# Optimization experiments

Hardware: AMD Instinct MI355X
Metric: run time of the kernel (lower is better)

The kernel has to match this reference:

```python
import jax, jax.numpy as jnp
from jax import lax
import numpy as np

D_MODEL = 1024
BATCH = 16
SEQ = 2048
DEPTH = 1

LRU_WIDTH = 512
LRU_HEADS = 8
LRU_BLOCK = LRU_WIDTH // LRU_HEADS
CONV_WIDTH = 4
LRU_C = 8.0
NSA_Q_HEADS = 8
NSA_KV_HEADS = 2
NSA_GROUP = NSA_Q_HEADS // NSA_KV_HEADS
HEAD_DIM = 64
NSA_WIDTH = NSA_Q_HEADS * HEAD_DIM
KV_WIDTH = NSA_KV_HEADS * HEAD_DIM
CMP_BLOCK = 32
CMP_STRIDE = 16
CMP_HIDDEN = 256
SLC_BLOCK = 64
SLC_TOP_N = 16
N_LOCAL_BLOCKS = 2
WINDOW = 512
WIN_QBLOCK = 128
SLC_QCHUNK = 32
ROPE_THETA = 10000.0
MIX_WIDTH = LRU_WIDTH + NSA_WIDTH
IN_SPLIT_SIZES = (LRU_WIDTH, LRU_WIDTH, NSA_WIDTH, KV_WIDTH, KV_WIDTH, KV_WIDTH, KV_WIDTH,
                  KV_WIDTH, KV_WIDTH, 3 * NSA_Q_HEADS)
IN_COLS = sum(IN_SPLIT_SIZES)
D_FF = 2816
ALPHA = (2.0 * DEPTH) ** 0.25
BETA = (8.0 * DEPTH) ** -0.25
LN_EPS = 1e-5
RMS_EPS = 1e-6
NEG = -1e30


def layer_norm(x, g, b):
    xf = x.astype(jnp.float32)
    mu = jnp.mean(xf, -1, keepdims=True)
    var = jnp.mean(jnp.square(xf - mu), -1, keepdims=True)
    return ((xf - mu) * lax.rsqrt(var + LN_EPS) * g + b).astype(x.dtype)


def rms_norm(x, g):
    xf = x.astype(jnp.float32)
    y = xf * lax.rsqrt(jnp.mean(xf * xf, -1, keepdims=True) + RMS_EPS)
    return (y * g).astype(x.dtype)


def swiglu_ffn(x, w_in, w_out):
    gate, up = jnp.split(x @ w_in, 2, axis=-1)
    return (jax.nn.silu(gate) * up) @ w_out


def rope(x):
    S = x.shape[1]
    half = HEAD_DIM // 2
    inv = ROPE_THETA ** (-jnp.arange(half, dtype=jnp.float32) / half)
    ang = jnp.arange(S, dtype=jnp.float32)[:, None] * inv[None, :]
    cos = jnp.cos(ang)[None, :, None, :]
    sin = jnp.sin(ang)[None, :, None, :]
    x1 = x[..., :half].astype(jnp.float32)
    x2 = x[..., half:].astype(jnp.float32)
    out = jnp.concatenate([x1 * cos - x2 * sin, x2 * cos + x1 * sin], axis=-1)
    return out.astype(x.dtype)


def causal_conv(x, w, b):
    S = x.shape[1]
    xp = jnp.pad(x, ((0, 0), (CONV_WIDTH - 1, 0), (0, 0)))
    y = b
    for j in range(CONV_WIDTH):
        y = y + xp[:, j:j + S] * w[j]
    return y


def rg_lru(x, w_a, b_a, w_x, b_x, lam):
    B, S, C = x.shape
    xh = x.reshape(B, S, LRU_HEADS, LRU_BLOCK)
    r = jax.nn.sigmoid(jnp.einsum('bshi,hij->bshj', xh, w_a) + b_a).reshape(B, S, C)
    i = jax.nn.sigmoid(jnp.einsum('bshi,hij->bshj', xh, w_x) + b_x).reshape(B, S, C)
    log_a = -LRU_C * r.astype(jnp.float32) * jax.nn.softplus(-lam.astype(jnp.float32))
    a = jnp.exp(log_a)
    mult = jnp.sqrt(-jnp.expm1(2.0 * log_a))
    mult = jnp.where(jnp.arange(S)[None, :, None] == 0, 1.0, mult)
    u = mult * (i * x).astype(jnp.float32)

    def combine(c1, c2):
        a1, b1 = c1
        a2, b2 = c2
        return a1 * a2, a2 * b1 + b2

    _, h = lax.associative_scan(combine, (a, u), axis=1)
    return h.astype(x.dtype)


def compress_blocks(k, pe, w1, w2):
    B, S, G, D = k.shape
    n_seg = S // CMP_STRIDE
    r = CMP_BLOCK // CMP_STRIDE
    n_cmp = n_seg - r + 1
    seg = k.reshape(B, n_seg, CMP_STRIDE, G, D)
    blocks = jnp.concatenate([seg[:, j:j + n_cmp] for j in range(r)], axis=2)
    blocks = blocks + pe[:, None, :]
    flat = blocks.transpose(0, 3, 1, 2, 4).reshape(B, G, n_cmp, CMP_BLOCK * D)
    return jax.nn.silu(flat @ w1) @ w2


def cmp_to_slc_overlap(n_cmp, n_blk):
    cs = np.arange(n_cmp) * CMP_STRIDE
    ce = cs + CMP_BLOCK - 1
    ss = np.arange(n_blk) * SLC_BLOCK
    se = ss + SLC_BLOCK - 1
    return ((cs[:, None] <= se[None, :]) & (ce[:, None] >= ss[None, :])).astype(np.float32)


def nsa_attention(q, k_cmp, v_cmp, k_slc, v_slc, k_win, v_win, gate_logits,
                  cmp_pe_k, cmp_w1_k, cmp_w2_k, cmp_pe_v, cmp_w1_v, cmp_w2_v):
    B, S = q.shape[0], q.shape[1]
    G, R, D = NSA_KV_HEADS, NSA_GROUP, HEAD_DIM
    scale = HEAD_DIM ** -0.5
    t = jnp.arange(S)
    qg = q.reshape(B, S, G, R, D).transpose(0, 2, 3, 1, 4)

    kc = compress_blocks(k_cmp, cmp_pe_k, cmp_w1_k, cmp_w2_k)
    vc = compress_blocks(v_cmp, cmp_pe_v, cmp_w1_v, cmp_w2_v)
    n_cmp = kc.shape[2]
    cmp_end = jnp.arange(n_cmp) * CMP_STRIDE + CMP_BLOCK - 1
    cmp_mask = cmp_end[None, :] <= t[:, None]
    s_cmp = jnp.einsum('bgrsd,bgnd->bgrsn', qg, kc).astype(jnp.float32) * scale
    p_cmp = jax.nn.softmax(jnp.where(cmp_mask, s_cmp, NEG), axis=-1)
    p_cmp = p_cmp * cmp_mask.any(-1)[:, None]
    o_cmp = jnp.einsum('bgrsn,bgnd->bgrsd', p_cmp.astype(vc.dtype), vc)

    n_blk = S // SLC_BLOCK
    overlap = jnp.asarray(cmp_to_slc_overlap(n_cmp, n_blk))
    imp = jnp.einsum('bgrsn,nj->bgsj', p_cmp, overlap)
    j = jnp.arange(n_blk)
    blk_valid = (j * SLC_BLOCK)[None, :] <= t[:, None]
    back = (t // SLC_BLOCK)[:, None] - j[None, :]
    forced = (j[None, :] == 0) | ((back >= 0) & (back < N_LOCAL_BLOCKS))
    score = jnp.where(blk_valid, jnp.where(forced, jnp.inf, imp), -jnp.inf)
    n_sel = min(SLC_TOP_N, n_blk)
    top_val, top_idx = lax.top_k(score, n_sel)
    sel_valid = top_val > -jnp.inf

    kb = k_slc.transpose(0, 2, 1, 3).reshape(B, G, n_blk, SLC_BLOCK, D)
    vb = v_slc.transpose(0, 2, 1, 3).reshape(B, G, n_blk, SLC_BLOCK, D)
    n_chunk = S // SLC_QCHUNK
    n_keys = n_sel * SLC_BLOCK
    q_ch = jnp.moveaxis(qg.reshape(B, G, R, n_chunk, SLC_QCHUNK, D), 3, 0)
    i_ch = jnp.moveaxis(top_idx.reshape(B, G, n_chunk, SLC_QCHUNK, n_sel), 2, 0)
    m_ch = jnp.moveaxis(sel_valid.reshape(B, G, n_chunk, SLC_QCHUNK, n_sel), 2, 0)
    starts = jnp.arange(n_chunk) * SLC_QCHUNK
    b_ix = jnp.arange(B)[:, None, None, None]
    g_ix = jnp.arange(G)[None, :, None, None]
    offs = jnp.arange(SLC_BLOCK)

    def sel_chunk(args):
        qc, ic, mc, c0 = args
        kg = kb[b_ix, g_ix, ic].reshape(B, G, SLC_QCHUNK, n_keys, D)
        vg = vb[b_ix, g_ix, ic].reshape(B, G, SLC_QCHUNK, n_keys, D)
        kpos = (ic[..., None] * SLC_BLOCK + offs).reshape(B, G, SLC_QCHUNK, n_keys)
        kval = jnp.broadcast_to(mc[..., None], mc.shape + (SLC_BLOCK,)).reshape(B, G, SLC_QCHUNK, n_keys)
        tq = c0 + jnp.arange(SLC_QCHUNK)
        mask = kval & (kpos <= tq[None, None, :, None])
        s = jnp.einsum('bgrtd,bgtkd->bgrtk', qc, kg).astype(jnp.float32) * scale
        p = jax.nn.softmax(jnp.where(mask[:, :, None], s, NEG), axis=-1)
        return jnp.einsum('bgrtk,bgtkd->bgrtd', p.astype(vg.dtype), vg)

    o_slc = lax.map(sel_chunk, (q_ch, i_ch, m_ch, starts))
    o_slc = jnp.moveaxis(o_slc, 0, 3).reshape(B, G, R, S, D)

    span = WINDOW + WIN_QBLOCK
    n_wb = S // WIN_QBLOCK
    pad = ((0, 0), (0, 0), (WINDOW, 0), (0, 0))
    kw = jnp.pad(k_win.transpose(0, 2, 1, 3), pad)
    vw = jnp.pad(v_win.transpose(0, 2, 1, 3), pad)
    q_wb = jnp.moveaxis(qg.reshape(B, G, R, n_wb, WIN_QBLOCK, D), 3, 0)

    def win_block(args):
        qb, i = args
        s0 = i * WIN_QBLOCK
        kk = lax.dynamic_slice_in_dim(kw, s0, span, axis=2)
        vv = lax.dynamic_slice_in_dim(vw, s0, span, axis=2)
        tq = s0 + jnp.arange(WIN_QBLOCK)
        kp = s0 - WINDOW + jnp.arange(span)
        diff = tq[:, None] - kp[None, :]
        mask = (diff >= 0) & (diff < WINDOW) & (kp >= 0)[None, :]
        s = jnp.einsum('bgrtd,bgkd->bgrtk', qb, kk).astype(jnp.float32) * scale
        p = jax.nn.softmax(jnp.where(mask, s, NEG), axis=-1)
        return jnp.einsum('bgrtk,bgkd->bgrtd', p.astype(vv.dtype), vv)

    o_win = lax.map(win_block, (q_wb, jnp.arange(n_wb)))
    o_win = jnp.moveaxis(o_win, 0, 3).reshape(B, G, R, S, D)

    g = jax.nn.sigmoid(gate_logits.reshape(B, S, G, R, 3).transpose(0, 2, 3, 1, 4))
    o = g[..., 0:1] * o_cmp + g[..., 1:2] * o_slc + g[..., 2:3] * o_win
    return o.transpose(0, 3, 1, 2, 4).reshape(B, S, NSA_WIDTH)


def hybrid_mixer(x, w_in, conv_w, conv_b, lru_w_a, lru_b_a, lru_w_x, lru_b_x, lru_lam,
                 cmp_pe_k, cmp_w1_k, cmp_w2_k, cmp_pe_v, cmp_w1_v, cmp_w2_v,
                 gn_lru, gn_nsa, w_out):
    B, S, _ = x.shape
    proj = x @ w_in
    cuts = np.cumsum(IN_SPLIT_SIZES)[:-1].tolist()
    (lru_x, lru_gate, q, k_cmp, v_cmp, k_slc, v_slc, k_win, v_win,
     gate_logits) = jnp.split(proj, cuts, axis=-1)

    h = rg_lru(causal_conv(lru_x, conv_w, conv_b), lru_w_a, lru_b_a, lru_w_x, lru_b_x, lru_lam)
    y_lru = h * jax.nn.gelu(lru_gate)

    def heads(a, n):
        return a.reshape(B, S, n, HEAD_DIM)
    y_nsa = nsa_attention(rope(heads(q, NSA_Q_HEADS)),
                          rope(heads(k_cmp, NSA_KV_HEADS)), heads(v_cmp, NSA_KV_HEADS),
                          rope(heads(k_slc, NSA_KV_HEADS)), heads(v_slc, NSA_KV_HEADS),
                          rope(heads(k_win, NSA_KV_HEADS)), heads(v_win, NSA_KV_HEADS),
                          gate_logits, cmp_pe_k, cmp_w1_k, cmp_w2_k, cmp_pe_v, cmp_w1_v, cmp_w2_v)

    y = jnp.concatenate([rms_norm(y_lru, gn_lru), rms_norm(y_nsa, gn_nsa)], axis=-1)
    return y @ w_out


def setup_inputs(seed: int = 0) -> dict:
    key = jax.random.key(seed)
    ks = jax.random.split(key, 32)
    f32 = jnp.float32
    L = DEPTH

    def nrm(k, shape, scale):
        return jax.random.normal(k, shape, f32) * scale

    u = jax.random.uniform(ks[12], (L, LRU_WIDTH), f32, 0.9, 0.999)
# ... rest of the reference not shown
```

## Files before the change

### kernel.hip

```cpp
#include <hip/hip_runtime.h>
#include <hip/hip_cooperative_groups.h>
#include <cstdio>
#include <cstdint>
namespace cg = cooperative_groups;

#define LAS __attribute__((address_space(3)))
typedef unsigned short bf16_t;
typedef short bf16x8 __attribute__((ext_vector_type(8)));
typedef short s16x4 __attribute__((ext_vector_type(4)));
typedef float f32x4 __attribute__((ext_vector_type(4)));
typedef float f32x16 __attribute__((ext_vector_type(16)));
typedef unsigned u32x4 __attribute__((ext_vector_type(4)));
typedef unsigned u32x2 __attribute__((ext_vector_type(2)));
typedef float f32x2_t __attribute__((ext_vector_type(2)));
typedef __bf16 bf16x2_t __attribute__((ext_vector_type(2)));

constexpr int DM = 1024, NBATCH = 16, SEQ = 2048, MTOK = NBATCH * SEQ;
constexpr int DFF = 2816, NFF2 = 5632, INCOLS = 2328, NPROJ = 2560;
constexpr float ALPHA = 1.189207115002721f;
constexpr float LN_EPS = 1e-5f, RMS_EPS = 1e-6f;
constexpr float L2E = 1.4426950408889634f;

constexpr size_t MiB = 1u << 20;
constexpr size_t WS_W1A = 2 * MiB, WS_W1B = 14 * MiB, WS_WMI = 20 * MiB, WS_WMO = 26 * MiB, WS_W2A = 28 * MiB, WS_W2B = 40 * MiB;
// ... 281 lines not shown
            *(u32x4*)(WT + (size_t)dn * K + k0 + 8 * c) = o;
        }
    }
    LDS_WAIT(); asm volatile("" ::: "memory");
}

__device__ __forceinline__ void p_prologue(Frame& F) {
    LAS float* scr = (LAS float*)(F.lds + F.wave * 16384);
    const int gw = F.bid * NWAVES + F.wave, NGW = F.G * NWAVES;
    bf16_t* W1A = (bf16_t*)(F.ws + WS_W1A); bf16_t* W1B = (bf16_t*)(F.ws + WS_W1B); bf16_t* WMI = (bf16_t*)(F.ws + WS_WMI); bf16_t* WMO = (bf16_t*)(F.ws + WS_WMO);
    bf16_t* W2A = (bf16_t*)(F.ws + WS_W2A); bf16_t* W2B = (bf16_t*)(F.ws + WS_W2B); bf16_t* WC1 = (bf16_t*)(F.ws + WS_WC1);
    constexpr int I_A = (DM / 64) * (NFF2 / 32), I_B = (DFF / 64) * (DM / 32), I_MI = (DM / 64) * ((INCOLS + 31) / 32), I_MO = (DM / 64) * (DM / 32), I_C = (2048 / 64) * (256 / 32);
    constexpr int NITEMS = 2 * I_A + 2 * I_B + I_MI + I_MO + 2 * I_C;
    for (int it = gw; it < NITEMS; it += NGW) {
        int r = it;
        if (r < I_A) { tr_item<1, false>(INP(1), DM, NFF2, W1A, scr, r, F.lane); continue; } r -= I_A;
        if (r < I_A) { tr_item<1, false>(INP(24), DM, NFF2, W2A, scr, r, F.lane); continue; } r -= I_A;
        if (r < I_B) { tr_item<0, false>(INP(2), DFF, DM, W1B, scr, r, F.lane); continue; } r -= I_B;
        if (r < I_B) { tr_item<0, false>(INP(25), DFF, DM, W2B, scr, r, F.lane); continue; } r -= I_B;
        if (r < I_MI) { tr_item<2, false>(INP(5), DM, INCOLS, WMI, scr, r, F.lane); continue; } r -= I_MI;
        if (r < I_MO) { tr_item<0, false>(INP(21), DM, DM, WMO, scr, r, F.lane); continue; } r -= I_MO;
        if (r < I_C) { tr_item<0, true>(INP(14), 2048, 256, WC1, scr, r, F.lane); continue; } r -= I_C;
        tr_item<0, false>(INP(17), 2048, 256, WC1 + (size_t)256 * 2048, scr, r, F.lane);
    }
    const int gt = F.bid * NTHREADS + F.tid, NGT = F.G * NTHREADS;
    { u32x4* z = (u32x4*)(WMI + (size_t)INCOLS * DM); const int nz = (NPROJ - INCOLS) * DM / 8;
      for (int i = gt; i < nz; i += NGT) z[i] = (u32x4){0u, 0u, 0u, 0u}; }
    { float* R = (float*)(F.ws + WS_ROPE);
      for (int i = gt; i < 2048 * 32; i += NGT) {
          const int t = i >> 5, k = i & 31;
          const float inv = __builtin_amdgcn_exp2f(-(float)k * 0.41524101186092029f);
          const float ang = (float)t * inv;
          const float kk = rintf(ang * 0.15915494309189535f);
          float rr = fmaf(-kk, 6.28318548202514648f, ang); rr = fmaf(-kk, -1.74845553e-7f, rr);
          const float fr = rr * 0.15915494309189535f;
          R[2 * i] = __builtin_amdgcn_cosf(fr); R[2 * i + 1] = __builtin_amdgcn_sinf(fr);
      } }
    { const float* x = INP(0); bf16_t* XB = (bf16_t*)(F.ws + WS_AB);
      for (int m = 2 * gw; m < MTOK; m += 2 * NGW) {
          const f32x4* xr = (const f32x4*)(x + (size_t)m * DM) + F.lane; u32x2* o = (u32x2*)(XB + (size_t)m * DM) + F.lane;
          f32x4 v[8];
#pragma unroll
          for (int j = 0; j < 8; ++j) v[j] = xr[64 * j];
#pragma unroll
          for (int j = 0; j < 8; ++j) o[64 * j] = (u32x2){pk2(v[j][0], v[j][1]), pk2(v[j][2], v[j][3])};
      } }
    if (F.bid < 64) {
        __syncthreads();
        const int wsel = F.bid >> 5, nb0 = (F.bid & 31) * 8;
        const float* pe = INP(wsel == 0 ? 13 : 16); const float* w1 = INP(wsel == 0 ? 14 : 17);
        float acc8[8];
#pragma unroll
        for (int e = 0; e < 8; ++e) acc8[e] = 0.f;
#pragma unroll
        for (int r4 = 0; r4 < 4; ++r4) {
            const int kk = F.tid * 4 + r4; const float pv = pe[kk];
            const f32x4 a = *(const f32x4*)(w1 + (size_t)kk * 256 + nb0), b = *(const f32x4*)(w1 + (size_t)kk * 256 + nb0 + 4);
            acc8[0] += pv * a[0]; acc8[1] += pv * a[1]; acc8[2] += pv * a[2]; acc8[3] += pv * a[3]; acc8[4] += pv * b[0]; acc8[5] += pv * b[1]; acc8[6] += pv * b[2]; acc8[7] += pv * b[3];
        }
        LAS float* red = (LAS float*)F.lds;
#pragma unroll
        for (int e = 0; e < 8; ++e) { const float sv = wave_sum(acc8[e]); if (F.lane == 0) red[F.wave * 8 + e] = sv; }
        __syncthreads();
        if (F.tid < 8) { float t = 0.f;
#pragma unroll
            for (int wv = 0; wv < 8; ++wv) t += red[wv * 8 + F.tid];
            ((float*)(F.ws + WS_CBIAS))[wsel * 256 + nb0 + F.tid] = t; }
        __syncthreads();
    }
}

template <bool OUT_F32>
__device__ __forceinline__ void p_layernorm(Frame& F, const bf16_t* Z, const float* g, const float* bta, bf16_t* OB, float* OF) {
    const int gw = F.bid * NWAVES + F.wave, NGW = F.G * NWAVES;
    float gv[16], bv[16];
#pragma unroll
    for (int e = 0; e < 16; ++e) { gv[e] = g[16 * F.lane + e]; bv[e] = bta[16 * F.lane + e]; }
    for (int m = 2 * gw; m < MTOK; m += 2 * NGW) {
        u32x4 raw[2][2];
#pragma unroll
        for (int rr = 0; rr < 2; ++rr) { const u32x4* zr = (const u32x4*)(Z + (size_t)(m + rr) * DM + 16 * F.lane); raw[rr][0] = zr[0]; raw[rr][1] = zr[1]; }
#pragma unroll
        for (int rr = 0; rr < 2; ++rr) {
            float v[16];
            const u32x4 a = raw[rr][0], b = raw[rr][1];
            v[0] = bflo(a.x); v[1] = bfhi(a.x); v[2] = bflo(a.y); v[3] = bfhi(a.y); v[4] = bflo(a.z); v[5] = bfhi(a.z); v[6] = bflo(a.w); v[7] = bfhi(a.w);
            v[8] = bflo(b.x); v[9] = bfhi(b.x); v[10] = bflo(b.y); v[11] = bfhi(b.y); v[12] = bflo(b.z); v[13] = bfhi(b.z); v[14] = bflo(b.w); v[15] = bfhi(b.w);
            float s = 0.f;
#pragma unroll
            for (int e = 0; e < 16; ++e) s += v[e];
            const float mean = wave_sum(s) * (1.f / DM); float s2 = 0.f;
#pragma unroll
            for (int e = 0; e < 16; ++e) { v[e] -= mean; s2 += v[e] * v[e]; }
            const float rstd = 1.f / sqrtf(wave_sum(s2) * (1.f / DM) + LN_EPS);
#pragma unroll
            for (int e = 0; e < 16; ++e) v[e] = v[e] * rstd * gv[e] + bv[e];
            if (OUT_F32) {
                f32x4* o = (f32x4*)(OF + (size_t)(m + rr) * DM + 16 * F.lane);
                o[0] = (f32x4){v[0], v[1], v[2], v[3]}; o[1] = (f32x4){v[4], v[5], v[6], v[7]}; o[2] = (f32x4){v[8], v[9], v[10], v[11]}; o[3] = (f32x4){v[12], v[13], v[14], v[15]};
            } else {
                u32x4* o = (u32x4*)(OB + (size_t)(m + rr) * DM + 16 * F.lane);
                u32x4 oa, ob; oa.x = pk2(v[0], v[1]); oa.y = pk2(v[2], v[3]); oa.z = pk2(v[4], v[5]); oa.w = pk2(v[6], v[7]);
                ob.x = pk2(v[8], v[9]); ob.y = pk2(v[10], v[11]); ob.z = pk2(v[12], v[13]); ob.w = pk2(v[14], v[15]);
                o[0] = oa; o[1] = ob;
            }
        }
    }
}

__device__ __forceinline__ void p_rmsnorm(Frame& F, bf16_t* Y, const float* gl, const float* gn) {
    const int gw = F.bid * NWAVES + F.wave, NGW = F.G * NWAVES;
    const float* gp = (F.lane < 32) ? (gl + 16 * F.lane) : (gn + 16 * (F.lane - 32));
    float gvv[16];
#pragma unroll
    for (int e = 0; e < 16; ++e) gvv[e] = gp[e];
    for (int m = gw; m < MTOK; m += NGW) {
        u32x4* yr = (u32x4*)(Y + (size_t)m * DM + 16 * F.lane);
        const u32x4 a = yr[0], b = yr[1];
        float v[16];
        v[0] = bflo(a.x); v[1] = bfhi(a.x); v[2] = bflo(a.y); v[3] = bfhi(a.y); v[4] = bflo(a.z); v[5] = bfhi(a.z); v[6] = bflo(a.w); v[7] = bfhi(a.w);
        v[8] = bflo(b.x); v[9] = bfhi(b.x); v[10] = bflo(b.y); v[11] = bfhi(b.y); v[12] = bflo(b.z); v[13] = bfhi(b.z); v[14] = bflo(b.w); v[15] = bfhi(b.w);
        float s = 0.f;
#pragma unroll
        for (int e = 0; e < 16; ++e) s += v[e] * v[e];
#pragma unroll
        for (int o = 1; o < 32; o <<= 1) s += __shfl_xor(s, o);
        const float r = 1.f / sqrtf(s * (1.f / 512.f) + RMS_EPS);
#pragma unroll
        for (int e = 0; e < 16; ++e) v[e] = v[e] * r * gvv[e];
        u32x4 oa, ob; oa.x = pk2(v[0], v[1]); oa.y = pk2(v[2], v[3]); oa.z = pk2(v[4], v[5]); oa.w = pk2(v[6], v[7]);
        ob.x = pk2(v[8], v[9]); ob.y = pk2(v[10], v[11]); ob.z = pk2(v[12], v[13]); ob.w = pk2(v[14], v[15]);
        yr[0] = oa; yr[1] = ob;
    }
}

__device__ __forceinline__ void p_kcvc(Frame& F) {
    const int gw = F.bid * NWAVES + F.wave, NGW = F.G * NWAVES;
    const bf16_t* HID = (const bf16_t*)(F.ws + WS_HID); bf16_t* KC = (bf16_t*)(F.ws + WS_KC); bf16_t* VCT = (bf16_t*)(F.ws + WS_VCT);
    for (int it = gw; it < 2 * 4096; it += NGW) {
        const int which = it >> 12, row = it & 4095, d = F.lane;
        const float* w2 = INP(which == 0 ? 15 : 18);
        const u32x4* hr = (const u32x4*)(HID + ((size_t)which * 4096 + row) * 256);
        float s = 0.f;
        for (int j8 = 0; j8 < 32; ++j8) {
            const u32x4 h = hr[j8]; const float* wp = w2 + (size_t)(8 * j8) * 64 + d;
            s += bflo(h.x) * wp[0] + bfhi(h.x) * wp[64] + bflo(h.y) * wp[128] + bfhi(h.y) * wp[192] + bflo(h.z) * wp[256] + bfhi(h.z) * wp[320] + bflo(h.w) * wp[384] + bfhi(h.w) * wp[448];
        }
        const unsigned hb = pk2(s, 0.f) & 0xffffu;
        if (which == 0) KC[(size_t)row * 64 + rope_d(d)] = (bf16_t)hb;
        else { const int bg = row >> 7, n = row & 127; VCT[((size_t)bg * 64 + d) * 128 + n] = (bf16_t)hb; }
    }
}

constexpr int LR_XBF = 0, LR_XF = 18432, LR_AS = 34816, LR_US = 51200, LR_WT = 67584, LR_SEGP = 76800, LR_SEGH = 78848, LR_CARRY = 80896;
__device__ __forceinline__ void lru_unit(Frame& F, int u) {
    const int b = u >> 4, h = (u >> 1) & 7, jh = u & 1;
    const int tid = F.tid, lane = F.lane, w = F.wave, quad = lane >> 4, l16 = lane & 15;
    const bf16_t* PROJ = (const bf16_t*)(F.ws + WS_ACT); bf16_t* Y = (bf16_t*)(F.ws + WS_Y);
    LAS unsigned char* lds = F.lds;
    LAS float* XF = (LAS float*)(lds + LR_XF); LAS float* AS = (LAS float*)(lds + LR_AS); LAS float* US = (LAS float*)(lds + LR_US);
    LAS float* SEGP = (LAS float*)(lds + LR_SEGP); LAS float* SEGH = (LAS float*)(lds + LR_SEGH); LAS float* CARRY = (LAS float*)(lds + LR_CARRY);
    LAS bf16_t* WT = (LAS bf16_t*)(lds + LR_WT);
    __syncthreads();
    for (int idx = tid; idx < 2 * 32 * 64; idx += NTHREADS) {
        const int gsel = idx >> 11, rem = idx & 2047, i = rem >> 5, j = rem & 31;
        const float* wsrc = INP(gsel == 0 ? 8 : 10);
        const float v = wsrc[((size_t)(h * 64 + i)) * 64 + 32 * jh + j];
        WT[(gsel * 32 + j) * 72 + i] = (bf16_t)(pk2(v, 0.f) & 0xffffu);
    }
    if (tid < 32) CARRY[tid] = 0.f;
    float ba[2], bx[2], c8[2];
#pragma unroll
    for (int nt = 0; nt < 2; ++nt) { const int c = 64 * h + 32 * jh + nt * 16 + l16; ba[nt] = INP(9)[c]; bx[nt] = INP(11)[c]; c8[nt] = 8.0f * log1pf(expf(-INP(12)[c])); }
    const int ca0 = 8 * (tid & 7);
    float cw[4][8], cb[8];
#pragma unroll
    for (int e = 0; e < 8; ++e) { cb[e] = INP(7)[64 * h + ca0 + e];
#pragma unroll
        for (int jt = 0; jt < 4; ++jt) cw[jt][e] = INP(6)[jt * 512 + 64 * h + ca0 + e]; }
    __syncthreads();
    for (int tb = 0; tb < 16; ++tb) {
        const int t0 = tb * 128;
#pragma unroll
        for (int half = 0; half < 2; ++half) {
            const int tt = (tid >> 3) + 64 * half, t = t0 + tt;
            float a[8];
#pragma unroll
            for (int e = 0; e < 8; ++e) a[e] = cb[e];
#pragma unroll
            for (int jt = 0; jt < 4; ++jt) {
                const int ts = t - 3 + jt;
                if (ts >= 0) {
                    const u32x4 raw = *(const u32x4*)(PROJ + ((size_t)(b * 2048 + ts)) * NPROJ + 64 * h + ca0);
                    a[0] += cw[jt][0] * bflo(raw.x); a[1] += cw[jt][1] * bfhi(raw.x); a[2] += cw[jt][2] * bflo(raw.y); a[3] += cw[jt][3] * bfhi(raw.y);
                    a[4] += cw[jt][4] * bflo(raw.z); a[5] += cw[jt][5] * bfhi(raw.z); a[6] += cw[jt][6] * bflo(raw.w); a[7] += cw[jt][7] * bfhi(raw.w);
                }
            }
            u32x4 pw; pw.x = pk2(a[0], a[1]); pw.y = pk2(a[2], a[3]); pw.z = pk2(a[4], a[5]); pw.w = pk2(a[6], a[7]);
            *(LAS u32x4*)(lds + LR_XBF + tt * 144 + ca0 * 2) = pw;
            if ((ca0 >> 5) == jh) {
                LAS f32x4* xf = (LAS f32x4*)(XF + tt * 32 + (ca0 & 31));
                xf[0] = (f32x4){a[0], a[1], a[2], a[3]}; xf[1] = (f32x4){a[4], a[5], a[6], a[7]};
            }
        }
        __syncthreads();
        {
            bf16x8 af[2];
#pragma unroll
            for (int s = 0; s < 2; ++s) af[s] = *(const LAS bf16x8*)(lds + LR_XBF + (16 * w + l16) * 144 + (s * 32 + quad * 8) * 2);
            f32x4 acc[2][2];
#pragma unroll
            for (int gsel = 0; gsel < 2; ++gsel)
#pragma unroll
                for (int nt = 0; nt < 2; ++nt) {
                    f32x4 c = {0.f, 0.f, 0.f, 0.f};
#pragma unroll
                    for (int s = 0; s < 2; ++s) { const bf16x8 bfr = *(const LAS bf16x8*)(lds + LR_WT + ((gsel * 32 + nt * 16 + l16) * 72 + s * 32 + quad * 8) * 2); c = __builtin_amdgcn_mfma_f32_16x16x32_bf16(af[s], bfr, c, 0, 0, 0); }
                    acc[gsel][nt] = c;
                }
#pragma unroll
            for (int nt = 0; nt < 2; ++nt)
#pragma unroll
                for (int j = 0; j < 4; ++j) {
                    const int tt = 16 * w + quad * 4 + j, ch = nt * 16 + l16;
                    const float r = fsigmoid(acc[0][nt][j] + ba[nt]), ig = fsigmoid(acc[1][nt][j] + bx[nt]);
                    const float la = -c8[nt] * r, av = expf(la);
                    const float mult = (t0 + tt == 0) ? 1.0f : sqrtf(-expm1f(2.0f * la));
                    AS[tt * 32 + ch] = av; US[tt * 32 + ch] = mult * ig * XF[tt * 32 + ch];
                }
        }
        __syncthreads();
        {
            const int ch = tid & 31, seg = tid >> 5;
            float P = 1.f, Hh = 0.f;
#pragma unroll
            for (int s = 0; s < 8; ++s) { const int ix = (seg * 8 + s) * 32 + ch; const float a = AS[ix]; Hh = a * Hh + US[ix]; P *= a; }
            SEGP[seg * 32 + ch] = P; SEGH[seg * 32 + ch] = Hh;
            __syncthreads();
            float c = CARRY[ch];
            for (int s2 = 0; s2 < seg; ++s2) c = SEGP[s2 * 32 + ch] * c + SEGH[s2 * 32 + ch];
#pragma unroll
            for (int s = 0; s < 8; ++s) { const int ix = (seg * 8 + s) * 32 + ch; c = AS[ix] * c + US[ix]; US[ix] = c; }
            __syncthreads();
            if (seg == 15) CARRY[ch] = c;
        }
        {
            const int tt = tid >> 2, cc = (tid & 3) * 8; const size_t row = (size_t)(b * 2048 + t0 + tt);
            const u32x4 raw = *(const u32x4*)(PROJ + row * NPROJ + 512 + 64 * h + 32 * jh + cc);
            float gt[8] = {bflo(raw.x), bfhi(raw.x), bflo(raw.y), bfhi(raw.y), bflo(raw.z), bfhi(raw.z), bflo(raw.w), bfhi(raw.w)};
            float o[8];
#pragma unroll
            for (int e = 0; e < 8; ++e) {
                const float x = gt[e], z = 0.7978845608028654f * (x + 0.044715f * x * x * x);
                const float th = 1.0f - 2.0f * __builtin_amdgcn_rcpf(1.0f + __builtin_amdgcn_exp2f(2.0f * z * L2E));
                o[e] = US[tt * 32 + cc + e] * (0.5f * x * (1.0f + th));
            }
            u32x4 pw; pw.x = pk2(o[0], o[1]); pw.y = pk2(o[2], o[3]); pw.z = pk2(o[4], o[5]); pw.w = pk2(o[6], o[7]);
            *(u32x4*)(Y + row * DM + 64 * h + 32 * jh + cc) = pw;
        }
    }
    __syncthreads();
}

constexpr int AT_KC = 0, AT_VC = 18432, AT_K = 35328, AT_V = 44544, AT_IMPP = 53248, AT_IMP = 87040, AT_SEL = 95488;
__device__ __forceinline__ int crow(int r, int hi) { return (r & 3) + 8 * (r >> 2) + 4 * hi; }
#define MFMA32(a, b, c) __builtin_amdgcn_mfma_f32_32x32x16_bf16((a), (b), (c), 0, 0, 0)
__device__ __forceinline__ f32x16 qk_tile(const LAS unsigned char* Kl, int krow0, const bf16x8 (&qf)[4], int i, int hi) {
    f32x16 p;
#pragma unroll
    for (int r = 0; r < 16; ++r) p[r] = 0.f;
    const LAS unsigned char* kp = Kl + (krow0 + i) * 144 + hi * 16;
#pragma unroll
    for (int d0 = 0; d0 < 4; ++d0) { const bf16x8 a = *(const LAS bf16x8*)(kp + d0 * 32); p = MFMA32(a, qf[d0], p); }
    return p;
}
__device__ __forceinline__ bf16x8 pack8(const f32x16& p, int s) {
    u32x4 w; w.x = pk2(p[8 * s], p[8 * s + 1]); w.y = pk2(p[8 * s + 2], p[8 * s + 3]); w.z = pk2(p[8 * s + 4], p[8 * s + 5]); w.w = pk2(p[8 * s + 6], p[8 * s + 7]);
    return __builtin_bit_cast(bf16x8, w);
}
__device__ __forceinline__ void pv_step(f32x16 (&o)[2], const LAS unsigned char* Vl, int VS, int kbase, bf16x8 pb, int i, int hi) {
#pragma unroll
    for (int d0t = 0; d0t < 2; ++d0t) {
        const LAS unsigned char* vp = Vl + (32 * d0t + i) * VS + (kbase + 4 * hi) * 2;
        const s16x4 lo = *(const LAS s16x4*)vp, hi4 = *(const LAS s16x4*)(vp + 16);
        const bf16x8 a = __builtin_shufflevector(lo, hi4, 0, 1, 2, 3, 4, 5, 6, 7);
        o[d0t] = MFMA32(a, pb, o[d0t]);
    }
}
template <int MODE>
__device__ __forceinline__ void attn_branch(const bf16_t* Kg, const bf16_t* VTg, int kt_lo, int kt_hi, unsigned selw, unsigned unionmask, int tq,
                                            const bf16x8 (&qf)[4], LAS unsigned char* lds, int tid, int i, int hi, float gate, f32x16 (&tot)[2]) {
    f32x16 o[2];
#pragma unroll
    for (int r = 0; r < 16; ++r) { o[0][r] = 0.f; o[1][r] = 0.f; }
    float m = -INFINITY, l = 0.f;
    for (int kt = kt_lo; kt <= kt_hi; ++kt) {
        if (MODE == 1 && !((unionmask >> kt) & 1u)) continue;
        {
            const int row = tid >> 3, ch = tid & 7;
            const u32x4 kv = *(const u32x4*)(Kg + (size_t)(kt * 64 + row) * NPROJ + ch * 8);
            const u32x4 vv = *(const u32x4*)(VTg + (size_t)row * 2048 + kt * 64 + ch * 8);
            *(LAS u32x4*)(lds + AT_K + row * 144 + ch * 16) = kv;
            LAS u32x2* vd = (LAS u32x2*)(lds + AT_V + row * 136 + ch * 16); vd[0] = (u32x2){vv.x, vv.y}; vd[1] = (u32x2){vv.z, vv.w};
        }
        __syncthreads();
        f32x16 p0 = qk_tile(lds + AT_K, 0, qf, i, hi), p1 = qk_tile(lds + AT_K, 32, qf, i, hi);
        const bool selbit = (MODE == 1) ? (((selw >> kt) & 1u) != 0u) : true;
        float mx = -INFINITY;
        const int rel = tq - kt * 64 - 4 * hi;
#pragma unroll
        for (int r = 0; r < 16; ++r) {
            const int cr0 = (r & 3) + 8 * (r >> 2), cr1 = cr0 + 32;
            const bool v0 = selbit && cr0 <= rel && (MODE == 1 || cr0 >= rel - 511);
            const bool v1 = selbit && cr1 <= rel && (MODE == 1 || cr1 >= rel - 511);
            p0[r] = v0 ? p0[r] : -INFINITY; p1[r] = v1 ? p1[r] : -INFINITY;
            mx = fmaxf(mx, fmaxf(p0[r], p1[r]));
        }
        mx = fmaxf(mx, __shfl_xor(mx, 32));
        const float mnew = fmaxf(m, mx), msafe = (mnew == -INFINITY) ? 0.f : mnew;
        const float alpha = __builtin_amdgcn_exp2f((m - msafe) * L2E);
        float ls = 0.f;
#pragma unroll
        for (int r = 0; r < 16; ++r) { p0[r] = __builtin_amdgcn_exp2f((p0[r] - msafe) * L2E); p1[r] = __builtin_amdgcn_exp2f((p1[r] - msafe) * L2E); ls += p0[r] + p1[r]; }
        l = l * alpha + ls; m = mnew;
#pragma unroll
        for (int r = 0; r < 16; ++r) { o[0][r] *= alpha; o[1][r] *= alpha; }
        pv_step(o, lds + AT_V, 136, 0, pack8(p0, 0), i, hi);
        pv_step(o, lds + AT_V, 136, 16, pack8(p0, 1), i, hi);
        pv_step(o, lds + AT_V, 136, 32, pack8(p1, 0), i, hi);
        pv_step(o, lds + AT_V, 136, 48, pack8(p1, 1), i, hi);
        __syncthreads();
    }
    l += __shfl_xor(l, 32);
    const float sc = gate / l;
#pragma unroll
    for (int r = 0; r < 16; ++r) { tot[0][r] += o[0][r] * sc; tot[1][r] += o[1][r] * sc; }
}

__device__ __forceinline__ void attn_unit(Frame& F, int b, int g, int qt) {
    const int tid = F.tid, lane = F.lane, w = F.wave, i = lane & 31, hi = lane >> 5, r = w >> 1;
    const int bg = b * 2 + g, t0 = qt * 64, tl = 32 * (w & 1) + i, tq = t0 + tl;
    const size_t row = (size_t)b * 2048 + tq;
    LAS unsigned char* lds = F.lds;
    const bf16_t* PROJ = (const bf16_t*)(F.ws + WS_ACT); bf16_t* Y = (bf16_t*)(F.ws + WS_Y);
    const bf16_t* KC = (const bf16_t*)(F.ws + WS_KC); const bf16_t* VCT = (const bf16_t*)(F.ws + WS_VCT); const bf16_t* VT = (const bf16_t*)(F.ws + WS_VT);
    bf16x8 qf[4];
    { const bf16_t* qp = PROJ + row * NPROJ + 1024 + 64 * (4 * g + r) + 8 * hi;
#pragma unroll
      for (int d0 = 0; d0 < 4; ++d0) qf[d0] = *(const bf16x8*)(qp + 16 * d0); }
    float g0, g1, g2;
    { const bf16_t* gp = PROJ + row * NPROJ + 2304 + (4 * g + r) * 3; g0 = fsigmoid(bf2f(gp[0])); g1 = fsigmoid(bf2f(gp[1])); g2 = fsigmoid(bf2f(gp[2])); }
#pragma unroll
    for (int c2 = 0; c2 < 2; ++c2) {
        const int idx = tid + NTHREADS * c2;
        { const int rk = idx >> 3, ch = idx & 7; const u32x4 v = *(const u32x4*)(KC + ((size_t)bg * 128 + rk) * 64 + ch * 8); *(LAS u32x4*)(lds + AT_KC + rk * 144 + ch * 16) = v; }
        { const int rd = idx >> 4, ch = idx & 15; const u32x4 v = *(const u32x4*)(VCT + ((size_t)bg * 64 + rd) * 128 + ch * 8);
          LAS u32x2* vd = (LAS u32x2*)(lds + AT_VC + rd * 264 + ch * 16); vd[0] = (u32x2){v.x, v.y}; vd[1] = (u32x2){v.z, v.w}; }
    }
    __syncthreads();
    f32x16 tot[2];
    {
        f32x16 p[4];
#pragma unroll
        for (int kt = 0; kt < 4; ++kt) p[kt] = qk_tile(lds + AT_KC, 32 * kt, qf, i, hi);
        const int nv = tq >= 31 ? (((tq - 31) >> 4) + 1) : 0;
        const int nvl = nv - 4 * hi;
        float mx = -INFINITY;
#pragma unroll
        for (int kt = 0; kt < 4; ++kt)
#pragma unroll
            for (int rr = 0; rr < 16; ++rr) { const int nc = 32 * kt + (rr & 3) + 8 * (rr >> 2); p[kt][rr] = (nc < nvl) ? p[kt][rr] : -INFINITY; mx = fmaxf(mx, p[kt][rr]); }
        mx = fmaxf(mx, __shfl_xor(mx, 32));
        const float msafe = (mx == -INFINITY) ? 0.f : mx;
        float ls = 0.f;
#pragma unroll
        for (int kt = 0; kt < 4; ++kt)
#pragma unroll
            for (int rr = 0; rr < 16; ++rr) { p[kt][rr] = __builtin_amdgcn_exp2f((p[kt][rr] - msafe) * L2E); ls += p[kt][rr]; }
        ls += __shfl_xor(ls, 32);
        const float inv = ls > 0.f ? 1.0f / ls : 0.f;
#pragma unroll
        for (int kt = 0; kt < 4; ++kt)
#pragma unroll
            for (int rr = 0; rr < 16; ++rr) p[kt][rr] *= inv;
        float Qs[16], rl[16];
#pragma unroll
        for (int q4 = 0; q4 < 16; ++q4) {
            const int kt = q4 >> 2, g4 = q4 & 3;
            Qs[q4] = (p[kt][4 * g4] + p[kt][4 * g4 + 1]) + (p[kt][4 * g4 + 2] + p[kt][4 * g4 + 3]);
            rl[q4] = __shfl_xor(p[kt][4 * g4 + 3], 32);
        }
        LAS float* impp = (LAS float*)(lds + AT_IMPP) + (r * 64 + tl) * 33;
#pragma unroll
        for (int q4 = 0; q4 < 16; ++q4) {
            const float ex = hi ? rl[q4] : (q4 > 0 ? rl[q4 > 0 ? q4 - 1 : 0] : 0.f);
            impp[8 * (q4 >> 2) + 2 * (q4 & 3) + hi] = Qs[q4] + ex;
        }
        f32x16 o[2];
#pragma unroll
        for (int rr = 0; rr < 16; ++rr) { o[0][rr] = 0.f; o[1][rr] = 0.f; }
#pragma unroll
        for (int kt = 0; kt < 4; ++kt)
#pragma unroll
            for (int s = 0; s < 2; ++s) pv_step(o, lds + AT_VC, 264, 32 * kt + 16 * s, pack8(p[kt], s), i, hi);
#pragma unroll
        for (int rr = 0; rr < 16; ++rr) { tot[0][rr] = o[0][rr] * g0; tot[1][rr] = o[1][rr] * g0; }
    }
    __syncthreads();
    {
        LAS float* IMPP = (LAS float*)(lds + AT_IMPP); LAS float* IMP = (LAS float*)(lds + AT_IMP); LAS unsigned* SEL = (LAS unsigned*)(lds + AT_SEL);
#pragma unroll
// ... 219 lines not shown
```

Measured before the change: 1.999 ms.

## Restructure RG-LRU scan into per-wave time chunks with two-pass carry propagation

The RG-LRU unit no longer walks 16 block-synchronous 128-step tiles with LDS round-trips for gates and segment scans. Each wave now owns a 256-step time chunk, keeps gate weights in registers, and does the scan inside the wave with shuffles. A first pass computes per-wave chunk summaries and a second pass recomputes the conv and gates with the carried-in state to produce outputs. This removes most __syncthreads and LDS traffic at the cost of redoing the conv and MFMA work twice, and it swaps expm1f for a polynomial/exp2 approximation.

```diff
diff --git a/kernel.hip b/kernel.hip
--- a/kernel.hip
+++ b/kernel.hip
@@ -457,111 +457,121 @@
     }
 }
 
-constexpr int LR_XBF = 0, LR_XF = 18432, LR_AS = 34816, LR_US = 51200, LR_WT = 67584, LR_SEGP = 76800, LR_SEGH = 78848, LR_CARRY = 80896;
+constexpr int LR2_XC = 0, LR2_XCW = 9216, LR2_SUM = 8 * 9216;
 __device__ __forceinline__ void lru_unit(Frame& F, int u) {
     const int b = u >> 4, h = (u >> 1) & 7, jh = u & 1;
-    const int tid = F.tid, lane = F.lane, w = F.wave, quad = lane >> 4, l16 = lane & 15;
+    const int lane = F.lane, w = F.wave, quad = lane >> 4, l16 = lane & 15, ca0 = 8 * (lane & 7), tg = lane >> 3;
     const bf16_t* PROJ = (const bf16_t*)(F.ws + WS_ACT); bf16_t* Y = (bf16_t*)(F.ws + WS_Y);
-    LAS unsigned char* lds = F.lds;
-    LAS float* XF = (LAS float*)(lds + LR_XF); LAS float* AS = (LAS float*)(lds + LR_AS); LAS float* US = (LAS float*)(lds + LR_US);
-    LAS float* SEGP = (LAS float*)(lds + LR_SEGP); LAS float* SEGH = (LAS float*)(lds + LR_SEGH); LAS float* CARRY = (LAS float*)(lds + LR_CARRY);
-    LAS bf16_t* WT = (LAS bf16_t*)(lds + LR_WT);
-    __syncthreads();
-    for (int idx = tid; idx < 2 * 32 * 64; idx += NTHREADS) {
-        const int gsel = idx >> 11, rem = idx & 2047, i = rem >> 5, j = rem & 31;
-        const float* wsrc = INP(gsel == 0 ? 8 : 10);
-        const float v = wsrc[((size_t)(h * 64 + i)) * 64 + 32 * jh + j];
-        WT[(gsel * 32 + j) * 72 + i] = (bf16_t)(pk2(v, 0.f) & 0xffffu);
-    }
-    if (tid < 32) CARRY[tid] = 0.f;
+    LAS unsigned char* xc = F.lds + LR2_XC + w * LR2_XCW;
+    LAS float* SUM = (LAS float*)(F.lds + LR2_SUM);
+    bf16x8 wf[2][2][2];
+#pragma unroll
+    for (int gsel = 0; gsel < 2; ++gsel)
+#pragma unroll
+        for (int nt = 0; nt < 2; ++nt)
+#pragma unroll
+            for (int sk = 0; sk < 2; ++sk) {
+                const float* wsrc = INP(gsel == 0 ? 8 : 10) + ((size_t)(h * 64 + sk * 32 + quad * 8)) * 64 + 32 * jh + nt * 16 + l16;
+                u32x4 pw; pw.x = pk2(wsrc[0], wsrc[64]); pw.y = pk2(wsrc[128], wsrc[192]); pw.z = pk2(wsrc[256], wsrc[320]); pw.w = pk2(wsrc[384], wsrc[448]);
+                wf[gsel][nt][sk] = __builtin_bit_cast(bf16x8, pw);
+            }
     float ba[2], bx[2], c8[2];
 #pragma unroll
     for (int nt = 0; nt < 2; ++nt) { const int c = 64 * h + 32 * jh + nt * 16 + l16; ba[nt] = INP(9)[c]; bx[nt] = INP(11)[c]; c8[nt] = 8.0f * log1pf(expf(-INP(12)[c])); }
-    const int ca0 = 8 * (tid & 7);
     float cw[4][8], cb[8];
 #pragma unroll
     for (int e = 0; e < 8; ++e) { cb[e] = INP(7)[64 * h + ca0 + e];
 #pragma unroll
         for (int jt = 0; jt < 4; ++jt) cw[jt][e] = INP(6)[jt * 512 + 64 * h + ca0 + e]; }
-    __syncthreads();
-    for (int tb = 0; tb < 16; ++tb) {
-        const int t0 = tb * 128;
-#pragma unroll
-        for (int half = 0; half < 2; ++half) {
-            const int tt = (tid >> 3) + 64 * half, t = t0 + tt;
-            float a[8];
-#pragma unroll
-            for (int e = 0; e < 8; ++e) a[e] = cb[e];
-#pragma unroll
-            for (int jt = 0; jt < 4; ++jt) {
-                const int ts = t - 3 + jt;
-                if (ts >= 0) {
-                    const u32x4 raw = *(const u32x4*)(PROJ + ((size_t)(b * 2048 + ts)) * NPROJ + 64 * h + ca0);
-                    a[0] += cw[jt][0] * bflo(raw.x); a[1] += cw[jt][1] * bfhi(raw.x); a[2] += cw[jt][2] * bflo(raw.y); a[3] += cw[jt][3] * bfhi(raw.y);
-                    a[4] += cw[jt][4] * bflo(raw.z); a[5] += cw[jt][5] * bfhi(raw.z); a[6] += cw[jt][6] * bflo(raw.w); a[7] += cw[jt][7] * bfhi(raw.w);
+    float hin[2] = {0.f, 0.f};
+#pragma unroll 1
+    for (int pass = 0; pass < 2; ++pass) {
+        float hc[2] = {hin[0], hin[1]}, pc[2] = {1.f, 1.f};
+#pragma unroll 1
+        for (int sub = 0; sub < 4; ++sub) {
+            const int t0 = 256 * w + 64 * sub;
+            {
+                u32x4 raw[11];
+#pragma unroll
+                for (int k = 0; k < 11; ++k) { const int ts = t0 + 8 * tg - 3 + k; raw[k] = (ts >= 0) ? *(const u32x4*)(PROJ + ((size_t)(b * 2048 + ts)) * NPROJ + 64 * h + ca0) : (u32x4){0u, 0u, 0u, 0u}; }
+#pragma unroll
+                for (int i = 0; i < 8; ++i) {
+                    float a[8];
+#pragma unroll
+                    for (int e = 0; e < 8; ++e) a[e] = cb[e];
+#pragma unroll
+                    for (int jt = 0; jt < 4; ++jt) { const u32x4 rw = raw[i + jt];
+                        a[0] += cw[jt][0] * bflo(rw.x); a[1] += cw[jt][1] * bfhi(rw.x); a[2] += cw[jt][2] * bflo(rw.y); a[3] += cw[jt][3] * bfhi(rw.y);
+                        a[4] += cw[jt][4] * bflo(rw.z); a[5] += cw[jt][5] * bfhi(rw.z); a[6] += cw[jt][6] * bflo(rw.w); a[7] += cw[jt][7] * bfhi(rw.w); }
+                    u32x4 pw; pw.x = pk2(a[0], a[1]); pw.y = pk2(a[2], a[3]); pw.z = pk2(a[4], a[5]); pw.w = pk2(a[6], a[7]);
+                    *(LAS u32x4*)(xc + (8 * tg + i) * 144 + ca0 * 2) = pw;
                 }
             }
-            u32x4 pw; pw.x = pk2(a[0], a[1]); pw.y = pk2(a[2], a[3]); pw.z = pk2(a[4], a[5]); pw.w = pk2(a[6], a[7]);
-            *(LAS u32x4*)(lds + LR_XBF + tt * 144 + ca0 * 2) = pw;
-            if ((ca0 >> 5) == jh) {
-                LAS f32x4* xf = (LAS f32x4*)(XF + tt * 32 + (ca0 & 31));
-                xf[0] = (f32x4){a[0], a[1], a[2], a[3]}; xf[1] = (f32x4){a[4], a[5], a[6], a[7]};
+#pragma unroll 1
+            for (int mt = 0; mt < 4; ++mt) {
+                const bf16x8 af0 = *(const LAS bf16x8*)(xc + (16 * mt + l16) * 144 + (quad * 8) * 2), af1 = *(const LAS bf16x8*)(xc + (16 * mt + l16) * 144 + (32 + quad * 8) * 2);
+                const int trow = t0 + 16 * mt + quad * 4;
+                float gt[2][4];
+                if (pass == 1) {
+#pragma unroll
+                    for (int nt = 0; nt < 2; ++nt)
+#pragma unroll
+                        for (int j = 0; j < 4; ++j) gt[nt][j] = bf2f(PROJ[((size_t)(b * 2048 + trow + j)) * NPROJ + 512 + 64 * h + 32 * jh + nt * 16 + l16]);
+                }
+                f32x4 acc[2][2];
+#pragma unroll
+                for (int gsel = 0; gsel < 2; ++gsel)
+#pragma unroll
+                    for (int nt = 0; nt < 2; ++nt) { f32x4 c = {0.f, 0.f, 0.f, 0.f}; c = __builtin_amdgcn_mfma_f32_16x16x32_bf16(af0, wf[gsel][nt][0], c, 0, 0, 0); c = __builtin_amdgcn_mfma_f32_16x16x32_bf16(af1, wf[gsel][nt][1], c, 0, 0, 0); acc[gsel][nt] = c; }
+#pragma unroll
+                for (int nt = 0; nt < 2; ++nt) {
+                    float av[4], uv[4];
+#pragma unroll
+                    for (int j = 0; j < 4; ++j) {
+                        const float xcv = bf2f(*(const LAS bf16_t*)(xc + (16 * mt + quad * 4 + j) * 144 + (32 * jh + nt * 16 + l16) * 2));
+                        const float r = fsigmoid(acc[0][nt][j] + ba[nt]), ig = fsigmoid(acc[1][nt][j] + bx[nt]);
+                        const float la = -c8[nt] * r, x2 = 2.0f * la;
+                        av[j] = __builtin_amdgcn_exp2f(la * L2E);
+                        const float em = (x2 > -0.3f) ? x2 * (1.0f + x2 * (0.5f + x2 * (0.16666667f + x2 * (0.041666668f + x2 * (0.0083333338f + x2 * 0.0013888889f)))))
+                                                      : (__builtin_amdgcn_exp2f(x2 * L2E) - 1.0f);
+                        const float mult = (trow + j == 0) ? 1.0f : __builtin_amdgcn_sqrtf(-em);
+                        uv[j] = mult * ig * xcv;
+                    }
+                    float P = av[0], H = uv[0];
+#pragma unroll
+                    for (int j = 1; j < 4; ++j) { H = av[j] * H + uv[j]; P *= av[j]; }
+                    float Pp = __shfl_up(P, 16), Hp = __shfl_up(H, 16);
+                    if (quad >= 1) { H = P * Hp + H; P = Pp * P; }
+                    Pp = __shfl_up(P, 32); Hp = __shfl_up(H, 32);
+                    if (quad >= 2) { H = P * Hp + H; P = Pp * P; }
+                    const float Pt = __shfl(P, 48 + l16), Ht = __shfl(H, 48 + l16);
+                    if (pass == 1) {
+                        float Pe = __shfl_up(P, 16), He = __shfl_up(H, 16);
+                        if (quad == 0) { Pe = 1.0f; He = 0.0f; }
+                        float hq = Pe * hc[nt] + He;
+#pragma unroll
+                        for (int j = 0; j < 4; ++j) {
+                            hq = av[j] * hq + uv[j];
+                            const float x = gt[nt][j], z = 0.7978845608028654f * (x + 0.044715f * x * x * x);
+                            const float th = 1.0f - 2.0f * __builtin_amdgcn_rcpf(1.0f + __builtin_amdgcn_exp2f(2.0f * z * L2E));
+                            const float yv = hq * (0.5f * x * (1.0f + th));
+                            Y[((size_t)(b * 2048 + trow + j)) * DM + 64 * h + 32 * jh + nt * 16 + l16] = (bf16_t)(pk2(yv, 0.f) & 0xffffu);
+                        }
+                    }
+                    hc[nt] = Pt * hc[nt] + Ht; pc[nt] *= Pt;
+                }
             }
         }
-        __syncthreads();
-        {
-            bf16x8 af[2];
-#pragma unroll
-            for (int s = 0; s < 2; ++s) af[s] = *(const LAS bf16x8*)(lds + LR_XBF + (16 * w + l16) * 144 + (s * 32 + quad * 8) * 2);
-            f32x4 acc[2][2];
-#pragma unroll
-            for (int gsel = 0; gsel < 2; ++gsel)
-#pragma unroll
-                for (int nt = 0; nt < 2; ++nt) {
-                    f32x4 c = {0.f, 0.f, 0.f, 0.f};
-#pragma unroll
-                    for (int s = 0; s < 2; ++s) { const bf16x8 bfr = *(const LAS bf16x8*)(lds + LR_WT + ((gsel * 32 + nt * 16 + l16) * 72 + s * 32 + quad * 8) * 2); c = __builtin_amdgcn_mfma_f32_16x16x32_bf16(af[s], bfr, c, 0, 0, 0); }
-                    acc[gsel][nt] = c;
-                }
-#pragma unroll
-            for (int nt = 0; nt < 2; ++nt)
-#pragma unroll
-                for (int j = 0; j < 4; ++j) {
-                    const int tt = 16 * w + quad * 4 + j, ch = nt * 16 + l16;
-                    const float r = fsigmoid(acc[0][nt][j] + ba[nt]), ig = fsigmoid(acc[1][nt][j] + bx[nt]);
-                    const float la = -c8[nt] * r, av = expf(la);
-                    const float mult = (t0 + tt == 0) ? 1.0f : sqrtf(-expm1f(2.0f * la));
-                    AS[tt * 32 + ch] = av; US[tt * 32 + ch] = mult * ig * XF[tt * 32 + ch];
-                }
-        }
-        __syncthreads();
-        {
-            const int ch = tid & 31, seg = tid >> 5;
-            float P = 1.f, Hh = 0.f;
-#pragma unroll
-            for (int s = 0; s < 8; ++s) { const int ix = (seg * 8 + s) * 32 + ch; const float a = AS[ix]; Hh = a * Hh + US[ix]; P *= a; }
-            SEGP[seg * 32 + ch] = P; SEGH[seg * 32 + ch] = Hh;
+        if (pass == 0) {
+            if (quad == 0) {
+#pragma unroll
+                for (int nt = 0; nt < 2; ++nt) { SUM[(w * 32 + nt * 16 + l16) * 2] = pc[nt]; SUM[(w * 32 + nt * 16 + l16) * 2 + 1] = hc[nt]; }
+            }
             __syncthreads();
-            float c = CARRY[ch];
-            for (int s2 = 0; s2 < seg; ++s2) c = SEGP[s2 * 32 + ch] * c + SEGH[s2 * 32 + ch];
-#pragma unroll
-            for (int s = 0; s < 8; ++s) { const int ix = (seg * 8 + s) * 32 + ch; c = AS[ix] * c + US[ix]; US[ix] = c; }
-            __syncthreads();
-            if (seg == 15) CARRY[ch] = c;
-        }
-        {
-            const int tt = tid >> 2, cc = (tid & 3) * 8; const size_t row = (size_t)(b * 2048 + t0 + tt);
-            const u32x4 raw = *(const u32x4*)(PROJ + row * NPROJ + 512 + 64 * h + 32 * jh + cc);
-            float gt[8] = {bflo(raw.x), bfhi(raw.x), bflo(raw.y), bfhi(raw.y), bflo(raw.z), bfhi(raw.z), bflo(raw.w), bfhi(raw.w)};
-            float o[8];
-#pragma unroll
-            for (int e = 0; e < 8; ++e) {
-                const float x = gt[e], z = 0.7978845608028654f * (x + 0.044715f * x * x * x);
-                const float th = 1.0f - 2.0f * __builtin_amdgcn_rcpf(1.0f + __builtin_amdgcn_exp2f(2.0f * z * L2E));
-                o[e] = US[tt * 32 + cc + e] * (0.5f * x * (1.0f + th));
+            for (int w2 = 0; w2 < w; ++w2) {
+#pragma unroll
+                for (int nt = 0; nt < 2; ++nt) hin[nt] = SUM[(w2 * 32 + nt * 16 + l16) * 2] * hin[nt] + SUM[(w2 * 32 + nt * 16 + l16) * 2 + 1];
             }
-            u32x4 pw; pw.x = pk2(o[0], o[1]); pw.y = pk2(o[2], o[3]); pw.z = pk2(o[4], o[5]); pw.w = pk2(o[6], o[7]);
-            *(u32x4*)(Y + row * DM + 64 * h + 32 * jh + cc) = pw;
         }
     }
     __syncthreads();
```

After: 1.881 ms. -5.9%, faster.
